# Kernel tuning notes

Hardware: AMD Instinct MI355X
Metric: run time of the kernel (lower is better)

Reference implementation:

```python
"""Hybrid decoder block: parallel short gated convolution + differential attention (ALiBi),
merged by per-channel sigmoid gates (Griffin-style), followed by a squared-ReLU MLP.

Inputs:  x (BATCH, SEQ, D_MODEL) float32 plus per-layer parameters stacked on a leading DEPTH axis.
Output:  (BATCH, SEQ, D_MODEL) float32.
"""
import math
import jax, jax.numpy as jnp
from jax import lax
import numpy as np

D_MODEL = 1024
BATCH = 4
SEQ = 4096
DEPTH = 1

CONV_WIDTH = D_MODEL // 2
CONV_K = 3
DIFF_HEADS = 4
DIFF_HEAD_DIM = 64
DIFF_V_DIM = 2 * DIFF_HEAD_DIM
DIFF_WIDTH = DIFF_HEADS * DIFF_V_DIM
N_BRANCHES = 2
IN_COLS = 3 * CONV_WIDTH + 3 * DIFF_WIDTH + N_BRANCHES * D_MODEL
D_FF = 4 * D_MODEL
Q_BLOCK = 128
RMS_EPS = 1e-6


def rmsnorm(x, g):
    xf = x.astype(jnp.float32)
    y = xf * lax.rsqrt(jnp.mean(xf * xf, axis=-1, keepdims=True) + RMS_EPS)
    return (y * g.astype(jnp.float32)).astype(x.dtype)


def alibi_slopes(n_heads):
    return np.array([2.0 ** (-8.0 * (h + 1) / n_heads) for h in range(n_heads)], dtype=np.float32)


def lambda_init_fn(layer_idx):
    return 0.8 - 0.6 * math.exp(-0.3 * layer_idx)


def short_gated_conv(b_gate, c_gate, v, conv_w):
    h = c_gate * v
    hp = jnp.pad(h, ((0, 0), (CONV_K - 1, 0), (0, 0)))
    S = h.shape[1]
    conv = (conv_w[0] * hp[:, 0:S] + conv_w[1] * hp[:, 1:S + 1] + conv_w[2] * hp[:, 2:S + 2])
    return b_gate * conv


def diff_attention(q, k, v, lam, slopes):
    Bsz, S, H = q.shape[0], q.shape[1], q.shape[2]
    nb = S // Q_BLOCK
    scale = DIFF_HEAD_DIM ** -0.5
    q_blocks = q.reshape(Bsz, nb, Q_BLOCK, H, 2, DIFF_HEAD_DIM).transpose(1, 0, 2, 3, 4, 5)
    starts = jnp.arange(nb, dtype=jnp.int32) * Q_BLOCK
    kpos = jnp.arange(S, dtype=jnp.int32)
    slopes_f = jnp.asarray(slopes, dtype=jnp.float32)

    def one_block(args):
        qb, start = args
        s = jnp.einsum('bqhcd,bkhcd->bhcqk', qb, k).astype(jnp.float32) * scale
        qpos = start + jnp.arange(Q_BLOCK, dtype=jnp.int32)
        dist = (qpos[:, None] - kpos[None, :])
        bias = -slopes_f[:, None, None, None] * dist.astype(jnp.float32)[None, None]
        s = jnp.where(dist >= 0, s + bias, -jnp.inf)
        p = jax.nn.softmax(s, axis=-1)
        a = p[:, :, 0] - lam * p[:, :, 1]
        return jnp.einsum('bhqk,bkhv->bqhv', a.astype(v.dtype), v)

    o = lax.map(one_block, (q_blocks, starts))
    return o.transpose(1, 0, 2, 3, 4).reshape(Bsz, S, H, DIFF_V_DIM)


def setup_inputs(seed: int = 0) -> dict:
    key = jax.random.key(seed)
    ks = jax.random.split(key, 20)
    f32 = jnp.float32
    nrm = lambda k, shape, s: (jax.random.normal(k, shape, f32) * s)
    gain = lambda k, shape: 1.0 + 0.05 * jax.random.normal(k, shape, f32)
    return {
        "x": jax.random.normal(ks[0], (BATCH, SEQ, D_MODEL), f32),
        "norm_mix_g": gain(ks[1], (DEPTH, D_MODEL)),
        "w_in": nrm(ks[2], (DEPTH, D_MODEL, IN_COLS), D_MODEL ** -0.5),
        "b_gate": nrm(ks[3], (DEPTH, N_BRANCHES * D_MODEL), 0.02),
        "conv_w": nrm(ks[4], (DEPTH, CONV_K, CONV_WIDTH), CONV_K ** -0.5),
        "lambda_q1": nrm(ks[5], (DEPTH, DIFF_HEAD_DIM), 0.1),
        "lambda_k1": nrm(ks[6], (DEPTH, DIFF_HEAD_DIM), 0.1),
        "lambda_q2": nrm(ks[7], (DEPTH, DIFF_HEAD_DIM), 0.1),
        "lambda_k2": nrm(ks[8], (DEPTH, DIFF_HEAD_DIM), 0.1),
        "subln_g": gain(ks[9], (DEPTH, DIFF_V_DIM)),
        "w_a_out": nrm(ks[10], (DEPTH, CONV_WIDTH, D_MODEL), CONV_WIDTH ** -0.5),
        "w_b_out": nrm(ks[11], (DEPTH, DIFF_WIDTH, D_MODEL), DIFF_WIDTH ** -0.5),
        "w_o": nrm(ks[12], (DEPTH, D_MODEL, D_MODEL), D_MODEL ** -0.5),
        "norm_mlp_g": gain(ks[13], (DEPTH, D_MODEL)),
        "w_mlp_in": nrm(ks[14], (DEPTH, D_MODEL, D_FF), D_MODEL ** -0.5),
        "w_mlp_out": nrm(ks[15], (DEPTH, D_FF, D_MODEL), D_FF ** -0.5),
        "norm_final_g": gain(ks[16], (D_MODEL,)),
    }


def reference(x, norm_mix_g, w_in, b_gate, conv_w, lambda_q1, lambda_k1, lambda_q2, lambda_k2,
              subln_g, w_a_out, w_b_out, w_o, norm_mlp_g, w_mlp_in, w_mlp_out, norm_final_g):
    Bsz, S, _ = x.shape
    slopes = alibi_slopes(DIFF_HEADS)
    c0 = CONV_WIDTH
    q0 = 3 * CONV_WIDTH
    g0 = q0 + 3 * DIFF_WIDTH
    for l in range(DEPTH):
        xn = rmsnorm(x, norm_mix_g[l])
        u = xn @ w_in[l]
        b_g, c_g, v_a = u[..., 0:c0], u[..., c0:2 * c0], u[..., 2 * c0:3 * c0]
        q = u[..., q0:q0 + DIFF_WIDTH].reshape(Bsz, S, DIFF_HEADS, 2, DIFF_HEAD_DIM)
        k = u[..., q0 + DIFF_WIDTH:q0 + 2 * DIFF_WIDTH].reshape(Bsz, S, DIFF_HEADS, 2, DIFF_HEAD_DIM)
        v = u[..., q0 + 2 * DIFF_WIDTH:g0].reshape(Bsz, S, DIFF_HEADS, DIFF_V_DIM)
        gates = jax.nn.sigmoid((u[..., g0:] + b_gate[l]).astype(jnp.float32)).astype(x.dtype)
        g_a, g_b = gates[..., :D_MODEL], gates[..., D_MODEL:]

        y_a = short_gated_conv(b_g, c_g, v_a, conv_w[l]) @ w_a_out[l]

        lam_init = lambda_init_fn(l)
        lam = (jnp.exp(jnp.sum(lambda_q1[l].astype(jnp.float32) * lambda_k1[l].astype(jnp.float32)))
               - jnp.exp(jnp.sum(lambda_q2[l].astype(jnp.float32) * lambda_k2[l].astype(jnp.float32)))
               + lam_init)
        o = diff_attention(q, k, v, lam, slopes)
        o = rmsnorm(o, subln_g[l]) * (1.0 - lam_init)
        y_b = o.reshape(Bsz, S, DIFF_WIDTH) @ w_b_out[l]

        x = x + (g_a * y_a + g_b * y_b) @ w_o[l]

        h = rmsnorm(x, norm_mlp_g[l]) @ w_mlp_in[l]
        x = x + jnp.square(jax.nn.relu(h)) @ w_mlp_out[l]
    return rmsnorm(x, norm_final_g)
```

## Files before the change

kernel.hip:

```cpp
#include <hip/hip_runtime.h>
#include <hip/hip_cooperative_groups.h>
#include <cstdio>
#include <cstdint>
#include <cmath>
namespace cg = cooperative_groups;
namespace pg8 {
#define PG8_LAS __attribute__((address_space(3)))
typedef unsigned short bf16_t;
typedef short bf16x8 __attribute__((ext_vector_type(8)));
typedef float f32x4 __attribute__((ext_vector_type(4)));
typedef unsigned u32x4 __attribute__((ext_vector_type(4)));
constexpr int BM = 256, BK = 64, HALF = 128, HTB = HALF * BK * 2  , STAGE_BYTES = 8 * HTB, NXCD = 8, WGM = 8;

__host__ __device__ __forceinline__ int lds_byte(int r, int c) { const int st = (r >> 4) * 2 + (c >> 5), rr = r & 15, cc = c & 31, ob = rr * 64 + cc * 2; return st * 1024 + (ob ^ (((ob >> 9) & 1) << 5)); }
__host__ __device__ __forceinline__ void stage_rc(int b, int& R, int& C) { const int st = b / 1024, sb = b % 1024, swz = sb ^ (((sb >> 9) & 1) << 5); R = (st >> 1) * 16 + swz / 64; C = (st & 1) * 32 + (swz % 64) / 2; }
__host__ __device__ __forceinline__ int perm32(int rho) { const int n = rho >> 4, i = rho & 15; return 8 * (i >> 2) + 4 * n + (i & 3); }

struct Unit { int pm, pn; };
struct Gemm { const bf16_t* A; const bf16_t* Bt; int M, N, K; };

struct StaticOrder {
    int nM, nN, nwg, G, c;
    __host__ __device__ void init(int M, int N, int G_, int c_) { nM = M / BM; nN = N / BM; nwg = nM * nN; G = G_; c = c_; }
    __host__ __device__ bool next(int i, Unit& u) const {
        const long L = (long)i * G + c; if (L >= nwg) return false;
        int wgid = (int)L; { const int q = nwg / NXCD, r = nwg % NXCD, xcd = wgid % NXCD, off = wgid / NXCD; wgid = (xcd < r ? xcd * (q + 1) : r * (q + 1) + (xcd - r) * q) + off; }
        const int nig = WGM * nN, gid = wgid / nig, fm = gid * WGM, gsz = (nM - fm) < WGM ? (nM - fm) : WGM;
        u.pm = fm + ((wgid % nig) % gsz); u.pn = (wgid % nig) / gsz; return true;
    }
    __device__ __forceinline__ void a_ready(const Unit&) const {}
    __device__ __forceinline__ void done(const Unit&) const {}
};

__device__ __forceinline__ unsigned cvt_pk_bf16(float lo, float hi) { unsigned r; asm volatile("v_cvt_pk_bf16_f32 %0, %1, %2" : "=v"(r) : "v"(lo), "v"(hi)); return r; }
__device__ __forceinline__ float bf_lo(unsigned w) { return __uint_as_float(w << 16); }
__device__ __forceinline__ float bf_hi(unsigned w) { return __uint_as_float(w & 0xffff0000u); }
__device__ __forceinline__ float sigmoidf_fast(float v) { return __builtin_amdgcn_rcpf(1.0f + __builtin_amdgcn_exp2f(-1.4426950408889634f * v)); }

struct EpiIn {
    static constexpr bool PERM = true, AFTER_DRAIN = false, CARRY = false;
    bf16_t* UA; bf16_t* UQ; bf16_t* GT; const float* bgate; float qscale;
    __device__ __forceinline__ void operator()(const f32x4 (&acc)[2][2][4][2], const Unit& u, int wr, int wc, int fr, int fq) const {
        const int row0 = u.pm * BM + wr * 64 + fr; const int ct = u.pn * BM;
        bf16_t* base; int colt, ldc, mode;
        if (ct < 1536) { base = UA; colt = ct; ldc = 1536; mode = 0; }
        else if (ct < 3072) { base = UQ; colt = ct - 1536; ldc = 1536; mode = (ct < 2048) ? 1 : 0; }
        else { base = GT; colt = ct - 3072; ldc = 2048; mode = 2; }
        const int col0 = colt + wc * 32 + 8 * fq;
        f32x4 bv[2][2];
#pragma unroll
        for (int bj = 0; bj < 2; ++bj)
#pragma unroll
            for (int n = 0; n < 2; ++n) bv[bj][n] = (mode == 2) ? *(const f32x4*)(bgate + col0 + bj * HALF + 4 * n) : (f32x4){0.f, 0.f, 0.f, 0.f};
        const float sc = (mode == 1) ? qscale : 1.0f;
#pragma unroll
        for (int ai = 0; ai < 2; ++ai)
#pragma unroll
            for (int m = 0; m < 4; ++m) { bf16_t* rowp = base + (size_t)(row0 + ai * HALF + m * 16) * ldc + col0;
#pragma unroll
                for (int bj = 0; bj < 2; ++bj) { f32x4 v0 = acc[ai][bj][m][0] + bv[bj][0], v1 = acc[ai][bj][m][1] + bv[bj][1];
                    if (mode == 2) {
#pragma unroll
                        for (int e = 0; e < 4; ++e) { v0[e] = sigmoidf_fast(v0[e]); v1[e] = sigmoidf_fast(v1[e]); }
                    }
                    v0 = v0 * sc; v1 = v1 * sc; u32x4 w; w.x = cvt_pk_bf16(v0[0], v0[1]); w.y = cvt_pk_bf16(v0[2], v0[3]); w.z = cvt_pk_bf16(v1[0], v1[1]); w.w = cvt_pk_bf16(v1[2], v1[3]);
                    *(u32x4*)(rowp + bj * HALF) = w; } }
    }
};

template <bool FIRST> struct EpiGate {
    static constexpr bool PERM = true, AFTER_DRAIN = false, CARRY = false;
    const bf16_t* GT; const bf16_t* Tin; bf16_t* O;
    __device__ __forceinline__ void operator()(const f32x4 (&acc)[2][2][4][2], const Unit& u, int wr, int wc, int fr, int fq) const {
        const int row0 = u.pm * BM + wr * 64 + fr; const int col0 = u.pn * BM + wc * 32 + 8 * fq;
#pragma unroll
        for (int ai = 0; ai < 2; ++ai)
#pragma unroll
            for (int m = 0; m < 4; ++m) { const size_t row = (size_t)(row0 + ai * HALF + m * 16);
#pragma unroll
                for (int bj = 0; bj < 2; ++bj) {
                    const u32x4 g = *(const u32x4*)(GT + row * 2048 + (FIRST ? 0 : 1024) + col0 + bj * HALF);
                    f32x4 v0 = acc[ai][bj][m][0], v1 = acc[ai][bj][m][1];
                    v0[0] *= bf_lo(g.x); v0[1] *= bf_hi(g.x); v0[2] *= bf_lo(g.y); v0[3] *= bf_hi(g.y);
                    v1[0] *= bf_lo(g.z); v1[1] *= bf_hi(g.z); v1[2] *= bf_lo(g.w); v1[3] *= bf_hi(g.w);
                    if (!FIRST) { const u32x4 t = *(const u32x4*)(Tin + row * 1024 + col0 + bj * HALF);
                        v0[0] += bf_lo(t.x); v0[1] += bf_hi(t.x); v0[2] += bf_lo(t.y); v0[3] += bf_hi(t.y);
                        v1[0] += bf_lo(t.z); v1[1] += bf_hi(t.z); v1[2] += bf_lo(t.w); v1[3] += bf_hi(t.w); }
                    u32x4 w; w.x = cvt_pk_bf16(v0[0], v0[1]); w.y = cvt_pk_bf16(v0[2], v0[3]); w.z = cvt_pk_bf16(v1[0], v1[1]); w.w = cvt_pk_bf16(v1[2], v1[3]);
                    *(u32x4*)(O + row * 1024 + col0 + bj * HALF) = w; } }
    }
};

template <bool WITH_BF16, bool F32OUT, bool BF16BASE> struct EpiRes {
    static constexpr bool PERM = false, AFTER_DRAIN = false, CARRY = false;
    const float* base; const bf16_t* baseb; float* out; bf16_t* ob; float* rowss;
    __device__ __forceinline__ void operator()(const f32x4 (&acc)[2][2][4][2], const Unit& u, int wr, int wc, int fr, int fq) const {
        typedef unsigned u32x2v __attribute__((ext_vector_type(2)));
        const int row0 = u.pm * BM + wr * 64 + fr; const int col0 = u.pn * BM + wc * 32 + 4 * fq;
#pragma unroll
        for (int ai = 0; ai < 2; ++ai)
#pragma unroll
            for (int m = 0; m < 4; ++m) { const int row = row0 + ai * HALF + m * 16; const size_t off = (size_t)row * 1024 + col0; float ss = 0.f;
#pragma unroll
                for (int bj = 0; bj < 2; ++bj)
#pragma unroll
                    for (int n = 0; n < 2; ++n) { f32x4 bs;
                        if (BF16BASE) { const u32x2v t = *(const u32x2v*)(baseb + off + bj * HALF + n * 16); bs = (f32x4){bf_lo(t.x), bf_hi(t.x), bf_lo(t.y), bf_hi(t.y)}; }
                        else bs = *(const f32x4*)(base + off + bj * HALF + n * 16);
                        const f32x4 v = bs + acc[ai][bj][m][n];
                        if (F32OUT) *(f32x4*)(out + off + bj * HALF + n * 16) = v;
                        ss += (v[0] * v[0] + v[1] * v[1]) + (v[2] * v[2] + v[3] * v[3]);
                        if (WITH_BF16) { u32x2v w; w.x = cvt_pk_bf16(v[0], v[1]); w.y = cvt_pk_bf16(v[2], v[3]); *(u32x2v*)(ob + off + bj * HALF + n * 16) = w; } }
                ss += __shfl_xor(ss, 16); ss += __shfl_xor(ss, 32);
                if (fq == 0) atomicAdd(rowss + row, ss); }
    }
};

struct EpiMlp {
    static constexpr bool PERM = true, AFTER_DRAIN = false, CARRY = false;
    bf16_t* O; const float* rowss; float eps;
    __device__ __forceinline__ void operator()(const f32x4 (&acc)[2][2][4][2], const Unit& u, int wr, int wc, int fr, int fq) const {
        const int row0 = u.pm * BM + wr * 64 + fr; const int col0 = u.pn * BM + wc * 32 + 8 * fq;
#pragma unroll
        for (int ai = 0; ai < 2; ++ai)
#pragma unroll
            for (int m = 0; m < 4; ++m) { const int row = row0 + ai * HALF + m * 16; const float rs = __builtin_amdgcn_rsqf(rowss[row] * (1.0f / 1024.0f) + eps);
                bf16_t* rowp = O + (size_t)row * 4096 + col0;
#pragma unroll
                for (int bj = 0; bj < 2; ++bj) { f32x4 v0 = acc[ai][bj][m][0] * rs, v1 = acc[ai][bj][m][1] * rs;
#pragma unroll
                    for (int e = 0; e < 4; ++e) { const float a = fmaxf(v0[e], 0.f), b = fmaxf(v1[e], 0.f); v0[e] = a * a; v1[e] = b * b; }
                    u32x4 w; w.x = cvt_pk_bf16(v0[0], v0[1]); w.y = cvt_pk_bf16(v0[2], v0[3]); w.z = cvt_pk_bf16(v1[0], v1[1]); w.w = cvt_pk_bf16(v1[2], v1[3]);
                    *(u32x4*)(rowp + bj * HALF) = w; } }
    }
};

struct EpiFinal {
    static constexpr bool PERM = false, AFTER_DRAIN = false, CARRY = false;
    const bf16_t* base; float* out; float* rowss; unsigned* cnt; const float* gfin; float eps;
    __device__ __forceinline__ void operator()(f32x4 (&acc)[2][2][4][2], const Unit& u, int wr, int wc, int fr, int fq) const {
        const int row0 = u.pm * BM + wr * 64 + fr; const int col0 = u.pn * BM + wc * 32 + 4 * fq;
#pragma unroll
        for (int ai = 0; ai < 2; ++ai)
#pragma unroll
            for (int m = 0; m < 4; ++m) { const int row = row0 + ai * HALF + m * 16; const size_t off = (size_t)row * 1024 + col0; float ss = 0.f;
#pragma unroll
                for (int bj = 0; bj < 2; ++bj)
#pragma unroll
                    for (int n = 0; n < 2; ++n) { typedef unsigned u32x2v __attribute__((ext_vector_type(2))); const u32x2v t = *(const u32x2v*)(base + off + bj * HALF + n * 16);
                        const f32x4 v = (f32x4){bf_lo(t.x), bf_hi(t.x), bf_lo(t.y), bf_hi(t.y)} + acc[ai][bj][m][n];
                        acc[ai][bj][m][n] = v; ss += (v[0] * v[0] + v[1] * v[1]) + (v[2] * v[2] + v[3] * v[3]); }
                ss += __shfl_xor(ss, 16); ss += __shfl_xor(ss, 32);
                if (fq == 0) __hip_atomic_store(rowss + (size_t)row * 16 + u.pn * 4 + wc, ss, __ATOMIC_RELAXED, __HIP_MEMORY_SCOPE_AGENT); }
        asm volatile("s_waitcnt vmcnt(0)" ::: "memory");
        unsigned* c = cnt + 64 * u.pm;
        if ((threadIdx.x & 63) == 0) __hip_atomic_fetch_add(c, 1u, __ATOMIC_RELAXED, __HIP_MEMORY_SCOPE_AGENT);
        { unsigned sp = 0;
          while ((unsigned)__builtin_amdgcn_readfirstlane(__hip_atomic_load(c, __ATOMIC_RELAXED, __HIP_MEMORY_SCOPE_AGENT)) < 32u) { __builtin_amdgcn_s_sleep(2); if (++sp > (1u << 22)) break; } }
        asm volatile("" ::: "memory");
#pragma unroll
        for (int ai = 0; ai < 2; ++ai)
#pragma unroll
            for (int m = 0; m < 4; ++m) { const int row = row0 + ai * HALF + m * 16; const size_t off = (size_t)row * 1024 + col0;
                float tot = 0.f;
#pragma unroll
                for (int e = 0; e < 4; ++e) tot += __hip_atomic_load(rowss + (size_t)row * 16 + 4 * fq + e, __ATOMIC_RELAXED, __HIP_MEMORY_SCOPE_AGENT);
                tot += __shfl_xor(tot, 16); tot += __shfl_xor(tot, 32);
                const float rs = __builtin_amdgcn_rsqf(tot * (1.0f / 1024.0f) + eps);
#pragma unroll
                for (int bj = 0; bj < 2; ++bj)
#pragma unroll
                    for (int n = 0; n < 2; ++n) { const f32x4 g = *(const f32x4*)(gfin + col0 + bj * HALF + n * 16);
                        *(f32x4*)(out + off + bj * HALF + n * 16) = acc[ai][bj][m][n] * rs * g; } }
    }
};

struct EpiGatePair {
    static constexpr bool PERM = true, AFTER_DRAIN = false, CARRY = true;
    const bf16_t* GT; bf16_t* O;
    __device__ __forceinline__ void operator()(f32x4 (&acc)[2][2][4][2], const Unit& u, int wr, int wc, int fr, int fq) const {
        const bool second = (u.pm >= 64);
        const int row0 = (u.pm & 63) * BM + wr * 64 + fr; const int col0 = (u.pn & 3) * BM + wc * 32 + 8 * fq;
#pragma unroll
        for (int ai = 0; ai < 2; ++ai)
#pragma unroll
            for (int m = 0; m < 4; ++m) { const size_t row = (size_t)(row0 + ai * HALF + m * 16);
// ... 131 lines not shown
    if constexpr (!ALIGN_EPI) { if (wr == 0) PG8_BAR; }
    PG8_BAR;
    if constexpr (Epi::AFTER_DRAIN) { E.fused(acc, cur, wr, wc, fr, fq, lds, wid, lane); S.done(cur); }
#undef PG8_SA
#undef PG8_SB
#undef PG8_STAGE
#undef PG8_LDA
#undef PG8_LDB
#undef PG8_MMA
#undef PG8_WAIT_V
#undef PG8_WAIT_L
#undef PG8_BAR
#undef PG8_SCHED
}
}

constexpr int NWAVES = 8;
constexpr int BATCH = 4, SEQ = 4096, D = 1024, M = BATCH * SEQ, NIN = 5120, FF = 4096, CW = 512, DW = 512, NH = 4;
constexpr float RMS_EPS = 1e-6f;
constexpr float LOG2E = 1.4426950408889634f;
#ifndef MK_N_LAUNCHES
#define MK_N_LAUNCHES 1
#endif
constexpr int N_PHASES = 8;
#ifndef PROBE_P2_PART
#define PROBE_P2_PART 3
#endif
#ifndef PROBE_DUP_MASK
#define PROBE_DUP_MASK 0
#endif
#define REPS(k) (1 + ((PROBE_DUP_MASK >> (k)) & 1))

constexpr size_t MiB = 1u << 20;
constexpr size_t WS_RSS1 = 0, WS_RSS2 = 65536;
constexpr size_t WS_BAR = 131072, WS_CNT = WS_BAR + 16384, WS_BAR_BYTES = 49152;
constexpr size_t WS_WIN = 1 * MiB;
constexpr size_t WS_WA = 11 * MiB, WS_WB = 12 * MiB;
constexpr size_t WS_WO = 13 * MiB;
constexpr size_t WS_WMI = 15 * MiB;
constexpr size_t WS_WMO = 23 * MiB;
constexpr size_t WS_SLOT = 31 * MiB;
constexpr size_t WS_XN = 32 * MiB;
constexpr size_t WS_UA = 64 * MiB;
constexpr size_t WS_UQ = 112 * MiB;
constexpr size_t WS_GT = 160 * MiB;
constexpr size_t WS_CA = 224 * MiB;
constexpr size_t WS_ON = 240 * MiB;
constexpr size_t WS_MB = 64 * MiB;
constexpr size_t WS_TB = 96 * MiB;
constexpr size_t WS_HB = 64 * MiB;
constexpr size_t WS_END = 256 * MiB;

constexpr int RING_BYTES = 131072;
constexpr int LDS_BYTES = 147456;

#define GAS __attribute__((address_space(1)))
#define LAS __attribute__((address_space(3)))
typedef unsigned short bf16;
typedef unsigned v4u __attribute__((ext_vector_type(4)));
typedef unsigned v2u __attribute__((ext_vector_type(2)));
typedef float f32x4 __attribute__((ext_vector_type(4)));
typedef float f32x16 __attribute__((ext_vector_type(16)));
typedef short bf16x8 __attribute__((ext_vector_type(8)));
typedef short s16x4 __attribute__((ext_vector_type(4)));
#define LDS_WAIT() asm volatile("s_waitcnt lgkmcnt(0)" ::: "memory")
__device__ __forceinline__ unsigned f2bf(float f) { unsigned u = __builtin_bit_cast(unsigned, f); return (u + 0x7fffu + ((u >> 16) & 1u)) >> 16; }
__device__ __forceinline__ unsigned pk2(float lo, float hi) { return f2bf(lo) | (f2bf(hi) << 16); }
__device__ __forceinline__ float bflo(unsigned w) { return __uint_as_float(w << 16); }
__device__ __forceinline__ float bfhi(unsigned w) { return __uint_as_float(w & 0xffff0000u); }
__device__ __forceinline__ float wave_sum(float v) {
#pragma unroll
    for (int o = 1; o < 64; o <<= 1) v += __shfl_xor(v, o);
    return v;
}

__device__ __forceinline__ void p0_transpose_item(const float* W, const float* gain, int K, int N, bf16* WT, LAS float* scr, int item, int lane) {
    const int nblk = N / 32, kb = item / nblk, nb = item % nblk, k0 = 64 * kb, n0 = 32 * nb;
    float wv_[32];
#pragma unroll
    for (int i = 0; i < 32; ++i) { const int kk = 2 * i + (lane >> 5); wv_[i] = W[(size_t)(k0 + kk) * N + n0 + (lane & 31)]; }
    if (gain) {
#pragma unroll
        for (int i = 0; i < 32; ++i) wv_[i] *= gain[k0 + 2 * i + (lane >> 5)];
    }
#pragma unroll
    for (int i = 0; i < 32; ++i) { const int kk = 2 * i + (lane >> 5); scr[kk * 33 + (lane & 31)] = wv_[i]; }
    LDS_WAIT(); asm volatile("" ::: "memory");
    const int c = lane & 7;
#pragma unroll
    for (int j = 0; j < 4; ++j) { const int n = (lane >> 3) + 8 * j; const LAS float* s = scr + (8 * c) * 33 + n;
        v4u o; o.x = pk2(s[0 * 33], s[1 * 33]); o.y = pk2(s[2 * 33], s[3 * 33]); o.z = pk2(s[4 * 33], s[5 * 33]); o.w = pk2(s[6 * 33], s[7 * 33]);
        *(GAS v4u*)(WT + (size_t)(n0 + n) * K + k0 + 8 * c) = o; }
    LDS_WAIT(); asm volatile("" ::: "memory");
}
__device__ __forceinline__ void rms_row_to_bf16(const float* xrow, const float* g, bf16* orow, int lane) {
    const GAS f32x4* xr = (const GAS f32x4*)xrow + lane; const GAS f32x4* gr = (const GAS f32x4*)g + lane;
    f32x4 v[4]; float s2 = 0.f;
#pragma unroll
    for (int j = 0; j < 4; ++j) { v[j] = xr[64 * j]; s2 += (v[j].x * v[j].x + v[j].y * v[j].y) + (v[j].z * v[j].z + v[j].w * v[j].w); }
    const float rstd = 1.f / sqrtf(wave_sum(s2) * (1.f / D) + RMS_EPS);
    GAS unsigned long long* o8 = (GAS unsigned long long*)orow + lane;
#pragma unroll
    for (int j = 0; j < 4; ++j) { const f32x4 gg = gr[64 * j];
        o8[64 * j] = (unsigned long long)pk2(v[j].x * rstd * gg.x, v[j].y * rstd * gg.y) | ((unsigned long long)pk2(v[j].z * rstd * gg.z, v[j].w * rstd * gg.w) << 32); }
}

__device__ __forceinline__ void rms_2rows_to_bf16(const float* xa, const float* xb, const float* g, bf16* oa, bf16* ob, int lane) {
    const GAS f32x4* xra = (const GAS f32x4*)xa + lane; const GAS f32x4* xrb = (const GAS f32x4*)xb + lane; const GAS f32x4* gr = (const GAS f32x4*)g + lane;
    f32x4 va[4], vb[4]; float sa = 0.f, sb = 0.f;
#pragma unroll
    for (int j = 0; j < 4; ++j) { va[j] = xra[64 * j]; vb[j] = xrb[64 * j]; }
#pragma unroll
    for (int j = 0; j < 4; ++j) { sa += (va[j].x * va[j].x + va[j].y * va[j].y) + (va[j].z * va[j].z + va[j].w * va[j].w); sb += (vb[j].x * vb[j].x + vb[j].y * vb[j].y) + (vb[j].z * vb[j].z + vb[j].w * vb[j].w); }
    const float ra = 1.f / sqrtf(wave_sum(sa) * (1.f / D) + RMS_EPS), rb = 1.f / sqrtf(wave_sum(sb) * (1.f / D) + RMS_EPS);
    GAS unsigned long long* o8a = (GAS unsigned long long*)oa + lane; GAS unsigned long long* o8b = (GAS unsigned long long*)ob + lane;
#pragma unroll
    for (int j = 0; j < 4; ++j) { const f32x4 gg = gr[64 * j];
        o8a[64 * j] = (unsigned long long)pk2(va[j].x * ra * gg.x, va[j].y * ra * gg.y) | ((unsigned long long)pk2(va[j].z * ra * gg.z, va[j].w * ra * gg.w) << 32);
        o8b[64 * j] = (unsigned long long)pk2(vb[j].x * rb * gg.x, vb[j].y * rb * gg.y) | ((unsigned long long)pk2(vb[j].z * rb * gg.z, vb[j].w * rb * gg.w) << 32); }
}

namespace att {
constexpr int PITCH = 1536;
constexpr int KROW = 128, VROW = 256;
constexpr int K0_OFF = 0, K1_OFF = 8192, V_OFF = 16384, STAGE = 32768;
static_assert(4 * STAGE <= RING_BYTES, "attention LDS map");
__device__ __forceinline__ void glds16(const void* gsrc, unsigned lds_dst) { unsigned keep;
    asm volatile("s_mov_b32 %0, m0\n\ts_mov_b32 m0, %2\n\ts_nop 0\n\tglobal_load_lds_dwordx4 %1, off\n\ts_mov_b32 m0, %0" : "=&s"(keep) : "v"(gsrc), "s"(lds_dst) : "memory"); }
__device__ __forceinline__ int crow(int r, int hi) { return (r & 3) + 8 * (r >> 2) + 4 * hi; }
__device__ __forceinline__ unsigned cvtpk(float lo, float hi) { unsigned r; asm volatile("v_cvt_pk_bf16_f32 %0, %1, %2" : "=v"(r) : "v"(lo), "v"(hi)); return r; }
__device__ __forceinline__ float max3f(float a, float b, float c) { float r; asm("v_max3_f32 %0, %1, %2, %3" : "=v"(r) : "v"(a), "v"(b), "v"(c)); return r; }
__device__ __forceinline__ s16x4 vtr(LAS const unsigned char* p) { return __builtin_bit_cast(s16x4, __builtin_amdgcn_ds_read_tr16_b64_v4i16((LAS s16x4*)p)); }

__device__ __forceinline__ void unit(int b, int h, int qb, const bf16* UQ, bf16* ON, const float* subg, float lam, LAS unsigned char* lds) {
    const int tid = threadIdx.x, lane = tid & 63, r32 = lane & 31, hi = lane >> 5;
    const int wid = __builtin_amdgcn_readfirstlane(tid >> 6), c = wid >> 2, w = wid & 3;
    const size_t seq0 = (size_t)b * SEQ;
    const int qw0 = 128 * qb + 32 * w, qpos = qw0 + r32;
    const float slope2 = exp2f(-2.0f * (float)(h + 1)) * LOG2E;
    int lanel = lane; asm volatile("" : "+v"(lanel));
    const int krow = 8 * wid + (lanel >> 3), kch = (lanel & 7) ^ ((krow >> 1) & 7);
    const bf16* gk = UQ + (seq0 + krow) * PITCH + 512 + h * 128 + kch * 8;
    const int vrow0 = 8 * wid + (lanel >> 4), vrow1 = vrow0 + 4;
    const int vch0 = (lanel & 15) ^ ((((vrow0 & 3) << 2)) | ((vrow0 >> 2) & 3)), vch1 = (lanel & 15) ^ ((((vrow1 & 3) << 2)) | ((vrow1 >> 2) & 3));
    const bf16* gv0 = UQ + (seq0 + vrow0) * PITCH + 1024 + h * 128 + vch0 * 8;
    const bf16* gv1 = UQ + (seq0 + vrow1) * PITCH + 1024 + h * 128 + vch1 * 8;
    const unsigned ldsb = (unsigned)(size_t)lds;
    const unsigned dk = ldsb + wid * 1024, dv = ldsb + V_OFF + wid * 2048;
#define DMA_TILE(tt) do { const size_t go_ = (size_t)(tt) * 64 * PITCH; const unsigned so_ = (unsigned)(((tt) & 3) * STAGE); \
        glds16(gk + go_, (unsigned)__builtin_amdgcn_readfirstlane(dk + so_ + K0_OFF)); glds16(gk + go_ + 64, (unsigned)__builtin_amdgcn_readfirstlane(dk + so_ + K1_OFF)); \
        glds16(gv0 + go_, (unsigned)__builtin_amdgcn_readfirstlane(dv + so_)); glds16(gv1 + go_, (unsigned)__builtin_amdgcn_readfirstlane(dv + so_ + 1024)); } while (0)
    const int NT = 2 * (qb + 1);
    DMA_TILE(0); DMA_TILE(1); if (NT > 2) DMA_TILE(2);
    LAS const unsigned char* kbase = lds + (c ? K1_OFF : K0_OFF) + r32 * KROW;
    const int kg = (r32 >> 1) & 7;
    int koff[4];
#pragma unroll
    for (int s = 0; s < 4; ++s) koff[s] = (((2 * s + hi) ^ kg) * 16);
    const int gi = lane & 15, vq = gi >> 2, vp = gi & 3, vdh = (lane >> 4) & 1;
    LAS const unsigned char* vb[4][2];
#pragma unroll
    for (int db = 0; db < 4; ++db)
#pragma unroll
        for (int sec = 0; sec < 2; ++sec)
            vb[db][sec] = lds + V_OFF + 256 * (4 * hi + vq) + 16 * ((((db ^ vq) & 3) << 2) | (((2 * vdh + (vp >> 1)) ^ ((hi + 2 * sec) & 3)) & 3)) + 8 * (vp & 1);
    bf16x8 qf[4];
    { const bf16* qp = UQ + (seq0 + qpos) * PITCH + h * 128 + c * 64 + hi * 8;
#pragma unroll
      for (int s = 0; s < 4; ++s) qf[s] = *(const bf16x8*)(qp + 16 * s); }
    asm volatile("" : "+v"(qf[0]), "+v"(qf[1]), "+v"(qf[2]), "+v"(qf[3]));
    f32x16 o[4];
#pragma unroll
    for (int db = 0; db < 4; ++db)
#pragma unroll
        for (int r = 0; r < 16; ++r) o[db][r] = 0.f;
    float mref = 0.f, lrun = 0.f;
    constexpr float THR = 60.0f;
#define VREAD(dst, kk) do { _Pragma("unroll") for (int db_ = 0; db_ < 4; ++db_) { \
        const s16x4 lo_ = vtr(vb[db_][0] + boff + 256 * 16 * (kk)), hh_ = vtr(vb[db_][1] + boff + 256 * (16 * (kk) + 8)); dst[db_] = (bf16x8){lo_[0], lo_[1], lo_[2], lo_[3], hh_[0], hh_[1], hh_[2], hh_[3]}; } } while (0)
#define MMA4(vv, pp) do { _Pragma("unroll") for (int db_ = 0; db_ < 4; ++db_) o[db_] = __builtin_amdgcn_mfma_f32_32x32x16_bf16(vv[db_], pp, o[db_], 0, 0, 0); } while (0)
#define SB() __builtin_amdgcn_sched_barrier(0)
    asm volatile("s_waitcnt vmcnt(0) lgkmcnt(0)\n\ts_barrier" ::: "memory");
    for (int t = 0; t < NT; ++t) {
        const int boff = (t & 3) * STAGE;
        if (t + 3 < NT) DMA_TILE(t + 3);
        const int kt0 = 64 * t;
        if (kt0 <= qw0 + 31) {
            f32x16 p0, p1;
            { const float base0 = fmaf(slope2, (float)(kt0 - qpos + 4 * hi), -mref), base1 = base0 + 32.0f * slope2;
#pragma unroll
              for (int r = 0; r < 16; ++r) { const float cr = (float)((r & 3) + 8 * (r >> 2)); p0[r] = fmaf(slope2, cr, base0); p1[r] = fmaf(slope2, cr, base1); } }
#pragma unroll
            for (int s = 0; s < 4; ++s) {
                const bf16x8 k0f = *(LAS const bf16x8*)(kbase + boff + koff[s]);
                const bf16x8 k1f = *(LAS const bf16x8*)(kbase + boff + 32 * KROW + koff[s]);
                p0 = __builtin_amdgcn_mfma_f32_32x32x16_bf16(k0f, qf[s], p0, 0, 0, 0);
                p1 = __builtin_amdgcn_mfma_f32_32x32x16_bf16(k1f, qf[s], p1, 0, 0, 0);
            }
            bf16x8 vA[4], vB[4];
            VREAD(vA, 0); SB();
            if (kt0 + 63 > qw0) {
#pragma unroll
                for (int r = 0; r < 16; ++r) { const int kv = kt0 + crow(r, hi); if (kv > qpos) p0[r] = -INFINITY; if (kv + 32 > qpos) p1[r] = -INFINITY; }
            }
            asm volatile("s_nop 15\n\ts_nop 3" : "+v"(p0), "+v"(p1));
            float mx = max3f(p0[0], p1[0], p0[1]), mx2 = max3f(p1[1], p0[2], p1[2]);
#pragma unroll
            for (int r = 3; r < 15; r += 2) { mx = max3f(mx, p0[r], p1[r]); mx2 = max3f(mx2, p0[r + 1], p1[r + 1]); }
            mx = max3f(mx, p0[15], p1[15]);
            mx = max3f(mx, mx2, __shfl_xor(fmaxf(mx, mx2), 32));
            if (t == 0 || __any(mx > THR)) {
                const float dl = (t == 0) ? mx : fmaxf(mx, 0.f);
                mref += dl;
                const float f = (t == 0) ? 1.0f : __builtin_amdgcn_exp2f(-dl);
                lrun *= f;
#pragma unroll
                for (int r = 0; r < 16; ++r) { p0[r] -= dl; p1[r] -= dl; }
#pragma unroll
                for (int db = 0; db < 4; ++db)
#pragma unroll
                    for (int r = 0; r < 16; ++r) o[db][r] *= f;
            }
            float ls = 0.f;
#pragma unroll
            for (int r = 0; r < 16; ++r) { p0[r] = __builtin_amdgcn_exp2f(p0[r]); p1[r] = __builtin_amdgcn_exp2f(p1[r]); ls += p0[r] + p1[r]; }
            lrun += ls;
            bf16x8 pa[4];
            { v4u x;
              x.x = cvtpk(p0[0], p0[1]); x.y = cvtpk(p0[2], p0[3]); x.z = cvtpk(p0[4], p0[5]); x.w = cvtpk(p0[6], p0[7]); pa[0] = __builtin_bit_cast(bf16x8, x);
              x.x = cvtpk(p0[8], p0[9]); x.y = cvtpk(p0[10], p0[11]); x.z = cvtpk(p0[12], p0[13]); x.w = cvtpk(p0[14], p0[15]); pa[1] = __builtin_bit_cast(bf16x8, x);
              x.x = cvtpk(p1[0], p1[1]); x.y = cvtpk(p1[2], p1[3]); x.z = cvtpk(p1[4], p1[5]); x.w = cvtpk(p1[6], p1[7]); pa[2] = __builtin_bit_cast(bf16x8, x);
              x.x = cvtpk(p1[8], p1[9]); x.y = cvtpk(p1[10], p1[11]); x.z = cvtpk(p1[12], p1[13]); x.w = cvtpk(p1[14], p1[15]); pa[3] = __builtin_bit_cast(bf16x8, x); }
            SB(); VREAD(vB, 1); SB(); MMA4(vA, pa[0]);
            SB(); VREAD(vA, 2); SB(); MMA4(vB, pa[1]);
            SB(); VREAD(vB, 3); SB(); MMA4(vA, pa[2]);
            SB(); MMA4(vB, pa[3]); SB();
        }
        if (t + 3 < NT) asm volatile("s_waitcnt vmcnt(8) lgkmcnt(0)\n\ts_barrier" ::: "memory");
        else if (t + 2 < NT) asm volatile("s_waitcnt vmcnt(4) lgkmcnt(0)\n\ts_barrier" ::: "memory");
        else asm volatile("s_waitcnt vmcnt(0) lgkmcnt(0)\n\ts_barrier" ::: "memory");
    }
#undef DMA_TILE
#undef VREAD
#undef MMA4
#undef SB
    lrun += __shfl_xor(lrun, 32);
    const float inv = 1.0f / lrun;
    LAS float* X = (LAS float*)lds;
    if (c == 1) {
        const float sc = inv * lam;
#pragma unroll
        for (int db = 0; db < 4; ++db)
#pragma unroll
            for (int r = 0; r < 16; ++r) X[(w * 64 + db * 16 + r) * 64 + lane] = o[db][r] * sc;
    }
    __syncthreads();
    if (c == 0) {
        float ss = 0.f;
#pragma unroll
        for (int db = 0; db < 4; ++db)
#pragma unroll
            for (int r = 0; r < 16; ++r) { const float d = o[db][r] * inv - X[(w * 64 + db * 16 + r) * 64 + lane]; o[db][r] = d; ss += d * d; }
        ss += __shfl_xor(ss, 32);
        const float rs = 0.8f / sqrtf(ss * (1.0f / 128.0f) + RMS_EPS);
        bf16* orow = ON + (seq0 + qpos) * DW + h * 128;
        f32x4 gsub[4][4];
#pragma unroll
        for (int db = 0; db < 4; ++db)
#pragma unroll
            for (int rg = 0; rg < 4; ++rg) gsub[db][rg] = *(const f32x4*)(subg + 32 * db + 8 * rg + 4 * hi);
        asm volatile("" ::: "memory");
#pragma unroll
        for (int db = 0; db < 4; ++db)
#pragma unroll
            for (int rg = 0; rg < 4; ++rg) { const int d0 = 32 * db + 8 * rg + 4 * hi; const f32x4 g = gsub[db][rg];
                v2u wv2; wv2.x = pk2(o[db][4 * rg] * rs * g.x, o[db][4 * rg + 1] * rs * g.y); wv2.y = pk2(o[db][4 * rg + 2] * rs * g.z, o[db][4 * rg + 3] * rs * g.w);
                *(v2u*)(orow + d0) = wv2; }
    }
    __syncthreads();
}
}

#define XB_TMO      128
#define XB_XCNT(j)  (256  + 64 * (j))
#define XB_XSUB(j)  (1280 + 64 * (j))
#define XB_XGEN(j)  (2304 + 64 * (j))
#define XB_TOP      3328
#define XB_TOPGEN   3392
#define XCD_BAR_WORDS 3456
#define XB_SPIN_CAP (1u << 18)

__device__ __forceinline__ unsigned xb_ld(unsigned* p)              { return __hip_atomic_load(p, __ATOMIC_RELAXED, __HIP_MEMORY_SCOPE_AGENT); }
__device__ __forceinline__ unsigned xb_add(unsigned* p, unsigned v) { return __hip_atomic_fetch_add(p, v, __ATOMIC_RELAXED, __HIP_MEMORY_SCOPE_AGENT); }
__device__ __forceinline__ unsigned xb_xcc_id() { return (unsigned)__builtin_amdgcn_s_getreg((3 << 11) | 20) & 0xFu; }
#define XB_SPIN(cond, bar) do { unsigned _sp = 0; while (cond) { __builtin_amdgcn_s_sleep(1); \
// ... 23 lines not shown
    nloc = mine > 0u ? mine : 1u; nx = cnt > 0u ? cnt : 1u;
}

__device__ __forceinline__ void xcd_barrier(const XcdBarrier& b) {
    asm volatile("s_waitcnt vmcnt(0)" ::: "memory");
    __syncthreads();
    if (threadIdx.x == 0) {
        unsigned* bar = b.bar;
        __builtin_amdgcn_s_waitcnt(0);
        unsigned nloc = b.st[0], nx = b.st[1];
        if (nloc == 0u) { xcd_barrier_complete(bar, b.x, nloc, nx); b.st[0] = nloc; b.st[1] = nx; }
        const unsigned old = xb_add(&bar[XB_XSUB(b.x)], 1u);
        const unsigned gen = old / nloc;
        if (old + 1u == (gen + 1u) * nloc) {
            __builtin_amdgcn_fence(__ATOMIC_RELEASE, "agent");
            asm volatile("s_waitcnt vmcnt(0)" ::: "memory");
            const unsigned og = xb_add(&bar[XB_TOP], 1u);
            const unsigned tg = og / nx;
            if (og + 1u == (tg + 1u) * nx) xb_add(&bar[XB_TOPGEN], 1u);
            else XB_SPIN(xb_ld(&bar[XB_TOPGEN]) == tg, bar);
            __builtin_amdgcn_fence(__ATOMIC_ACQUIRE, "agent");
            xb_add(&bar[XB_XGEN(b.x)], 1u);
            asm volatile("s_waitcnt vmcnt(0)" ::: "memory");
        } else {
            XB_SPIN(xb_ld(&bar[XB_XGEN(b.x)]) == gen, bar);
            __builtin_amdgcn_fence(__ATOMIC_ACQUIRE, "agent");
            asm volatile("s_waitcnt vmcnt(0)" ::: "memory");
        }
    }
    __syncthreads();
}

struct Args { const float* in[17]; float* out; unsigned char* ws; int ph_lo, ph_hi; };
static_assert(sizeof(Args) == 17 * 8 + 8 + 8 + 8, "Args has no padding");

__global__ void __launch_bounds__(NWAVES * 64, 2) fwd_kernel(Args args) {
    extern __shared__ __attribute__((aligned(16))) unsigned char lds_raw[];
    LAS unsigned char* lds = (LAS unsigned char*)lds_raw;
    cg::grid_group grid = cg::this_grid();
    const int tid = threadIdx.x, lane = tid & 63, wave = __builtin_amdgcn_readfirstlane(tid >> 6);
    const int G = gridDim.x, bx = blockIdx.x;
    const int vcu = (G % 8 == 0) ? (bx % 8) * (G / 8) + bx / 8 : bx;
    unsigned char* ws = args.ws;
    const float* x = args.in[0]; const float* norm_mix_g = args.in[1]; const float* w_in = args.in[2]; const float* b_gate = args.in[3]; const float* conv_w = args.in[4];
    const float* lq1 = args.in[5]; const float* lk1 = args.in[6]; const float* lq2 = args.in[7]; const float* lk2 = args.in[8]; const float* subln_g = args.in[9];
    const float* w_a_out = args.in[10]; const float* w_b_out = args.in[11]; const float* w_o = args.in[12]; const float* norm_mlp_g = args.in[13];
    const float* w_mlp_in = args.in[14]; const float* w_mlp_out = args.in[15]; const float* norm_final_g = args.in[16];
    float* out = args.out;
    float* rss1 = (float*)(ws + WS_RSS1); float* rss2 = (float*)(ws + WS_RSS2);
    bf16 *Win = (bf16*)(ws + WS_WIN), *Wa = (bf16*)(ws + WS_WA), *Wb = (bf16*)(ws + WS_WB), *Wo = (bf16*)(ws + WS_WO), *Wmi = (bf16*)(ws + WS_WMI), *Wmo = (bf16*)(ws + WS_WMO);
    bf16 *XN = (bf16*)(ws + WS_XN), *UA = (bf16*)(ws + WS_UA), *UQ = (bf16*)(ws + WS_UQ), *GT = (bf16*)(ws + WS_GT), *CA = (bf16*)(ws + WS_CA), *ON = (bf16*)(ws + WS_ON);
    bf16 *MB = (bf16*)(ws + WS_MB), *TB = (bf16*)(ws + WS_TB), *HB = (bf16*)(ws + WS_HB);
    const int lo = args.ph_lo, hi = args.ph_hi;
    volatile LAS unsigned* MISC = (volatile LAS unsigned*)(lds + RING_BYTES + 512);
    if (tid < 2) MISC[tid] = 0u;
    __syncthreads();
    if (args.ph_lo < 0) grid.sync();
    const XcdBarrier bar = xcd_barrier_post((unsigned*)(ws + WS_BAR), MISC);
#define IN(k) (lo <= (k) && (k) < hi)
#define SEAM(k) do { if (IN(k) && IN((k) + 1)) { xcd_barrier(bar); } } while (0)

    if (IN(0)) _Pragma("unroll") for (int rep_ = 0; rep_ < REPS(0); ++rep_) {
        if (rep_) grid.sync();
        LAS float* scr = (LAS float*)(lds + wave * 16384);
        const int gw = vcu * NWAVES + wave, NGW = G * NWAVES;
        constexpr int I_IN = (D / 64) * (NIN / 32), I_A = (CW / 64) * (D / 32), I_B = I_A, I_O = (D / 64) * (D / 32), I_MI = (D / 64) * (FF / 32), I_MO = (FF / 64) * (D / 32);
        constexpr int NITEMS = I_IN + I_A + I_B + I_O + I_MI + I_MO;
        for (int it = gw; it < NITEMS; it += NGW) {
            int r = it;
            if (r < I_IN) { p0_transpose_item(w_in, nullptr, D, NIN, Win, scr, r, lane); continue; } r -= I_IN;
            if (r < I_A) { p0_transpose_item(w_a_out, nullptr, CW, D, Wa, scr, r, lane); continue; } r -= I_A;
            if (r < I_B) { p0_transpose_item(w_b_out, nullptr, DW, D, Wb, scr, r, lane); continue; } r -= I_B;
            if (r < I_O) { p0_transpose_item(w_o, nullptr, D, D, Wo, scr, r, lane); continue; } r -= I_O;
            if (r < I_MI) { p0_transpose_item(w_mlp_in, norm_mlp_g, D, FF, Wmi, scr, r, lane); continue; } r -= I_MI;
            p0_transpose_item(w_mlp_out, nullptr, FF, D, Wmo, scr, r, lane);
        }
        for (int m = gw; m < M; m += 2 * NGW) {
            if (m + NGW < M) rms_2rows_to_bf16(x + (size_t)m * D, x + (size_t)(m + NGW) * D, norm_mix_g, XN + (size_t)m * D, XN + (size_t)(m + NGW) * D, lane);
            else rms_row_to_bf16(x + (size_t)m * D, norm_mix_g, XN + (size_t)m * D, lane);
        }
        for (int i = bx * (NWAVES * 64) + tid; i < M; i += G * NWAVES * 64) { rss1[i] = 0.f; rss2[i] = 0.f; }
    }
    SEAM(0);

    if (IN(1)) _Pragma("unroll") for (int rep_ = 0; rep_ < REPS(1); ++rep_) {
        if (rep_) grid.sync();
        pg8::Gemm g{XN, Win, M, NIN, D}; pg8::StaticOrder S; S.init(M, NIN, G, bx);
        pg8::EpiIn E{UA, UQ, GT, b_gate, 0.125f * LOG2E};
        pg8::gemm_phase<pg8::EpiIn, pg8::StaticOrder, true, true>(lds, g, S, E);
    }
    SEAM(1);

    if (IN(2)) _Pragma("unroll") for (int rep_ = 0; rep_ < REPS(2); ++rep_) {
        if (rep_) grid.sync();
        float lam;
        { const float a = wave_sum(lq1[lane] * lk1[lane]), b2 = wave_sum(lq2[lane] * lk2[lane]); lam = expf(a) - expf(b2) + 0.2f; }
        if (rep_ == 0 || (PROBE_P2_PART & 1)) for (int p = vcu; p < 256; p += G) {
            const int bh = p >> 4, s = p & 15;
            att::unit(bh >> 2, bh & 3, 31 - s, UQ, ON, subln_g, lam, lds);
            att::unit(bh >> 2, bh & 3, s, UQ, ON, subln_g, lam, lds);
        }
        if (rep_ == 0 || (PROBE_P2_PART & 2)) for (int grp = (bx * (NWAVES * 64) + tid) >> 6; grp < M / 8; grp += (G * NWAVES * 64) >> 6) {
            const int t0 = grp * 8, ch = (tid & 63) * 8, ts0 = t0 & (SEQ - 1);
            const bf16* row = UA + (size_t)t0 * 1536 + ch;
            f32x4 wa[3], wb[3];
#pragma unroll
            for (int k = 0; k < 3; ++k) { wa[k] = *(const f32x4*)(conv_w + k * 512 + ch); wb[k] = *(const f32x4*)(conv_w + k * 512 + ch + 4); }
// ... 100 lines not shown
```

Baseline: 710.5 us.

## Register-staged K/V prefetch with padded LDS, and bpermute-transposed epilogue stores

The attention loop stops using global_load_lds DMA into swizzled LDS and instead prefetches K/V tiles into registers, then writes them into LDS rows padded to 144/320 bytes. The LDS ring grows to match, barriers now happen only every other tile, and the MFMA/V-read interleave is pinned with sched_group_barrier. Separately, the input-projection and MLP epilogues shuffle each 16-byte output fragment across lanes with ds_bpermute so that stores become more contiguous per row. The cost is more VGPRs, extra LDS traffic for the shuffles, and a larger LDS footprint that may reduce occupancy.

```diff
diff --git a/kernel.hip b/kernel.hip
--- a/kernel.hip
+++ b/kernel.hip
@@ -37,6 +37,14 @@
 __device__ __forceinline__ float bf_hi(unsigned w) { return __uint_as_float(w & 0xffff0000u); }
 __device__ __forceinline__ float sigmoidf_fast(float v) { return __builtin_amdgcn_rcpf(1.0f + __builtin_amdgcn_exp2f(-1.4426950408889634f * v)); }
 
+
+__device__ __forceinline__ u32x4 xpose16(u32x4 w, int srcaddr) {
+    u32x4 r;
+    r.x = (unsigned)__builtin_amdgcn_ds_bpermute(srcaddr, (int)w.x); r.y = (unsigned)__builtin_amdgcn_ds_bpermute(srcaddr, (int)w.y);
+    r.z = (unsigned)__builtin_amdgcn_ds_bpermute(srcaddr, (int)w.z); r.w = (unsigned)__builtin_amdgcn_ds_bpermute(srcaddr, (int)w.w);
+    return r;
+}
+
 struct EpiIn {
     static constexpr bool PERM = true, AFTER_DRAIN = false, CARRY = false;
     bf16_t* UA; bf16_t* UQ; bf16_t* GT; const float* bgate; float qscale;
@@ -47,6 +55,8 @@
         else if (ct < 3072) { base = UQ; colt = ct - 1536; ldc = 1536; mode = (ct < 2048) ? 1 : 0; }
         else { base = GT; colt = ct - 3072; ldc = 2048; mode = 2; }
         const int col0 = colt + wc * 32 + 8 * fq;
+        const int ln = threadIdx.x & 63, sfr = ln >> 2, sfq = ln & 3, srca = (sfr + 16 * sfq) * 4;
+        const int srow0 = u.pm * BM + wr * 64 + sfr, scol0 = colt + wc * 32 + 8 * sfq;
         f32x4 bv[2][2];
 #pragma unroll
         for (int bj = 0; bj < 2; ++bj)
@@ -56,7 +66,7 @@
 #pragma unroll
         for (int ai = 0; ai < 2; ++ai)
 #pragma unroll
-            for (int m = 0; m < 4; ++m) { bf16_t* rowp = base + (size_t)(row0 + ai * HALF + m * 16) * ldc + col0;
+            for (int m = 0; m < 4; ++m) { bf16_t* rowp = base + (size_t)(srow0 + ai * HALF + m * 16) * ldc + scol0;
 #pragma unroll
                 for (int bj = 0; bj < 2; ++bj) { f32x4 v0 = acc[ai][bj][m][0] + bv[bj][0], v1 = acc[ai][bj][m][1] + bv[bj][1];
                     if (mode == 2) {
@@ -64,7 +74,7 @@
                         for (int e = 0; e < 4; ++e) { v0[e] = sigmoidf_fast(v0[e]); v1[e] = sigmoidf_fast(v1[e]); }
                     }
                     v0 = v0 * sc; v1 = v1 * sc; u32x4 w; w.x = cvt_pk_bf16(v0[0], v0[1]); w.y = cvt_pk_bf16(v0[2], v0[3]); w.z = cvt_pk_bf16(v1[0], v1[1]); w.w = cvt_pk_bf16(v1[2], v1[3]);
-                    *(u32x4*)(rowp + bj * HALF) = w; } }
+                    *(u32x4*)(rowp + bj * HALF) = xpose16(w, srca); } }
     }
 };
 
@@ -121,17 +131,19 @@
     bf16_t* O; const float* rowss; float eps;
     __device__ __forceinline__ void operator()(const f32x4 (&acc)[2][2][4][2], const Unit& u, int wr, int wc, int fr, int fq) const {
         const int row0 = u.pm * BM + wr * 64 + fr; const int col0 = u.pn * BM + wc * 32 + 8 * fq;
+        const int ln = threadIdx.x & 63, sfr = ln >> 2, sfq = ln & 3, srca = (sfr + 16 * sfq) * 4;
+        const int srow0 = u.pm * BM + wr * 64 + sfr, scol0 = u.pn * BM + wc * 32 + 8 * sfq;
 #pragma unroll
         for (int ai = 0; ai < 2; ++ai)
 #pragma unroll
             for (int m = 0; m < 4; ++m) { const int row = row0 + ai * HALF + m * 16; const float rs = __builtin_amdgcn_rsqf(rowss[row] * (1.0f / 1024.0f) + eps);
-                bf16_t* rowp = O + (size_t)row * 4096 + col0;
+                bf16_t* rowp = O + (size_t)(srow0 + ai * HALF + m * 16) * 4096 + scol0;
 #pragma unroll
                 for (int bj = 0; bj < 2; ++bj) { f32x4 v0 = acc[ai][bj][m][0] * rs, v1 = acc[ai][bj][m][1] * rs;
 #pragma unroll
                     for (int e = 0; e < 4; ++e) { const float a = fmaxf(v0[e], 0.f), b = fmaxf(v1[e], 0.f); v0[e] = a * a; v1[e] = b * b; }
                     u32x4 w; w.x = cvt_pk_bf16(v0[0], v0[1]); w.y = cvt_pk_bf16(v0[2], v0[3]); w.z = cvt_pk_bf16(v1[0], v1[1]); w.w = cvt_pk_bf16(v1[2], v1[3]);
-                    *(u32x4*)(rowp + bj * HALF) = w; } }
+                    *(u32x4*)(rowp + bj * HALF) = xpose16(w, srca); } }
     }
 };
 
@@ -369,7 +381,8 @@
 constexpr size_t WS_END = 256 * MiB;
 
 constexpr int RING_BYTES = 131072;
-constexpr int LDS_BYTES = 147456;
+constexpr int ATT_LDS = 4 * 38912;
+constexpr int LDS_BYTES = ATT_LDS + 1024;
 
 #define GAS __attribute__((address_space(1)))
 #define LAS __attribute__((address_space(3)))
@@ -439,11 +452,9 @@
 
 namespace att {
 constexpr int PITCH = 1536;
-constexpr int KROW = 128, VROW = 256;
-constexpr int K0_OFF = 0, K1_OFF = 8192, V_OFF = 16384, STAGE = 32768;
-static_assert(4 * STAGE <= RING_BYTES, "attention LDS map");
-__device__ __forceinline__ void glds16(const void* gsrc, unsigned lds_dst) { unsigned keep;
-    asm volatile("s_mov_b32 %0, m0\n\ts_mov_b32 m0, %2\n\ts_nop 0\n\tglobal_load_lds_dwordx4 %1, off\n\ts_mov_b32 m0, %0" : "=&s"(keep) : "v"(gsrc), "s"(lds_dst) : "memory"); }
+constexpr int KROW = 144, VROW = 320;
+constexpr int K0_OFF = 0, K1_OFF = 64 * KROW, V_OFF = 2 * 64 * KROW, STAGE = V_OFF + 64 * VROW;
+static_assert(4 * STAGE == ATT_LDS && 65536 <= 2 * STAGE, "attention LDS map");
 __device__ __forceinline__ int crow(int r, int hi) { return (r & 3) + 8 * (r >> 2) + 4 * hi; }
 __device__ __forceinline__ unsigned cvtpk(float lo, float hi) { unsigned r; asm volatile("v_cvt_pk_bf16_f32 %0, %1, %2" : "=v"(r) : "v"(lo), "v"(hi)); return r; }
 __device__ __forceinline__ float max3f(float a, float b, float c) { float r; asm("v_max3_f32 %0, %1, %2, %3" : "=v"(r) : "v"(a), "v"(b), "v"(c)); return r; }
@@ -455,32 +466,14 @@
     const size_t seq0 = (size_t)b * SEQ;
     const int qw0 = 128 * qb + 32 * w, qpos = qw0 + r32;
     const float slope2 = exp2f(-2.0f * (float)(h + 1)) * LOG2E;
-    int lanel = lane; asm volatile("" : "+v"(lanel));
-    const int krow = 8 * wid + (lanel >> 3), kch = (lanel & 7) ^ ((krow >> 1) & 7);
+    int tidl = tid; asm volatile("" : "+v"(tidl));
+    const int krow = tidl >> 3, kch = tidl & 7, vrow = tidl >> 4, vch = tidl & 15;
     const bf16* gk = UQ + (seq0 + krow) * PITCH + 512 + h * 128 + kch * 8;
-    const int vrow0 = 8 * wid + (lanel >> 4), vrow1 = vrow0 + 4;
-    const int vch0 = (lanel & 15) ^ ((((vrow0 & 3) << 2)) | ((vrow0 >> 2) & 3)), vch1 = (lanel & 15) ^ ((((vrow1 & 3) << 2)) | ((vrow1 >> 2) & 3));
-    const bf16* gv0 = UQ + (seq0 + vrow0) * PITCH + 1024 + h * 128 + vch0 * 8;
-    const bf16* gv1 = UQ + (seq0 + vrow1) * PITCH + 1024 + h * 128 + vch1 * 8;
-    const unsigned ldsb = (unsigned)(size_t)lds;
-    const unsigned dk = ldsb + wid * 1024, dv = ldsb + V_OFF + wid * 2048;
-#define DMA_TILE(tt) do { const size_t go_ = (size_t)(tt) * 64 * PITCH; const unsigned so_ = (unsigned)(((tt) & 3) * STAGE); \
-        glds16(gk + go_, (unsigned)__builtin_amdgcn_readfirstlane(dk + so_ + K0_OFF)); glds16(gk + go_ + 64, (unsigned)__builtin_amdgcn_readfirstlane(dk + so_ + K1_OFF)); \
-        glds16(gv0 + go_, (unsigned)__builtin_amdgcn_readfirstlane(dv + so_)); glds16(gv1 + go_, (unsigned)__builtin_amdgcn_readfirstlane(dv + so_ + 1024)); } while (0)
-    const int NT = 2 * (qb + 1);
-    DMA_TILE(0); DMA_TILE(1); if (NT > 2) DMA_TILE(2);
-    LAS const unsigned char* kbase = lds + (c ? K1_OFF : K0_OFF) + r32 * KROW;
-    const int kg = (r32 >> 1) & 7;
-    int koff[4];
-#pragma unroll
-    for (int s = 0; s < 4; ++s) koff[s] = (((2 * s + hi) ^ kg) * 16);
-    const int gi = lane & 15, vq = gi >> 2, vp = gi & 3, vdh = (lane >> 4) & 1;
-    LAS const unsigned char* vb[4][2];
-#pragma unroll
-    for (int db = 0; db < 4; ++db)
-#pragma unroll
-        for (int sec = 0; sec < 2; ++sec)
-            vb[db][sec] = lds + V_OFF + 256 * (4 * hi + vq) + 16 * ((((db ^ vq) & 3) << 2) | (((2 * vdh + (vp >> 1)) ^ ((hi + 2 * sec) & 3)) & 3)) + 8 * (vp & 1);
+    const bf16* gv = UQ + (seq0 + vrow) * PITCH + 1024 + h * 128 + vch * 8;
+    const unsigned wk = krow * KROW + kch * 16, wv = V_OFF + vrow * VROW + vch * 16;
+    LAS const unsigned char* kbase = lds + (c ? K1_OFF : K0_OFF) + r32 * KROW + hi * 16;
+    const int gi = lane & 15;
+    LAS const unsigned char* vbase = lds + V_OFF + (4 * hi + (gi >> 2)) * VROW + (16 * ((lane >> 4) & 1) + 4 * (gi & 3)) * 2;
     bf16x8 qf[4];
     { const bf16* qp = UQ + (seq0 + qpos) * PITCH + h * 128 + c * 64 + hi * 8;
 #pragma unroll
@@ -493,14 +486,25 @@
         for (int r = 0; r < 16; ++r) o[db][r] = 0.f;
     float mref = 0.f, lrun = 0.f;
     constexpr float THR = 60.0f;
-#define VREAD(dst, kk) do { _Pragma("unroll") for (int db_ = 0; db_ < 4; ++db_) { \
-        const s16x4 lo_ = vtr(vb[db_][0] + boff + 256 * 16 * (kk)), hh_ = vtr(vb[db_][1] + boff + 256 * (16 * (kk) + 8)); dst[db_] = (bf16x8){lo_[0], lo_[1], lo_[2], lo_[3], hh_[0], hh_[1], hh_[2], hh_[3]}; } } while (0)
+    const int NT = 2 * (qb + 1);
+    v4u sk0, sk1, sv0, sv1;
+    sk0 = *(const v4u*)gk; sk1 = *(const v4u*)(gk + 64); sv0 = *(const v4u*)gv; sv1 = *(const v4u*)(gv + 32 * PITCH);
+    *(LAS v4u*)(lds + K0_OFF + wk) = sk0; *(LAS v4u*)(lds + K1_OFF + wk) = sk1; *(LAS v4u*)(lds + wv) = sv0; *(LAS v4u*)(lds + wv + 32 * VROW) = sv1;
+    asm volatile("" : "+v"(qf[0]), "+v"(qf[1]), "+v"(qf[2]), "+v"(qf[3]));
+    { const size_t go = (size_t)64 * PITCH; sk0 = *(const v4u*)(gk + go); sk1 = *(const v4u*)(gk + go + 64); sv0 = *(const v4u*)(gv + go); sv1 = *(const v4u*)(gv + go + 32 * PITCH); }
+    *(LAS v4u*)(lds + STAGE + K0_OFF + wk) = sk0; *(LAS v4u*)(lds + STAGE + K1_OFF + wk) = sk1; *(LAS v4u*)(lds + STAGE + wv) = sv0; *(LAS v4u*)(lds + STAGE + wv + 32 * VROW) = sv1;
+    if (NT > 2) { const size_t go = (size_t)128 * PITCH; sk0 = *(const v4u*)(gk + go); sk1 = *(const v4u*)(gk + go + 64); sv0 = *(const v4u*)(gv + go); sv1 = *(const v4u*)(gv + go + 32 * PITCH); }
+    asm volatile("s_waitcnt lgkmcnt(0)\n\ts_barrier" ::: "memory");
+#define VREAD(dst, kk) do { _Pragma("unroll") for (int db_ = 0; db_ < 4; ++db_) { LAS const unsigned char* vp_ = vbase + boff + (16 * (kk)) * VROW + db_ * 64; \
+        const s16x4 lo_ = vtr(vp_), hh_ = vtr(vp_ + 8 * VROW); dst[db_] = (bf16x8){lo_[0], lo_[1], lo_[2], lo_[3], hh_[0], hh_[1], hh_[2], hh_[3]}; } } while (0)
 #define MMA4(vv, pp) do { _Pragma("unroll") for (int db_ = 0; db_ < 4; ++db_) o[db_] = __builtin_amdgcn_mfma_f32_32x32x16_bf16(vv[db_], pp, o[db_], 0, 0, 0); } while (0)
 #define SB() __builtin_amdgcn_sched_barrier(0)
-    asm volatile("s_waitcnt vmcnt(0) lgkmcnt(0)\n\ts_barrier" ::: "memory");
     for (int t = 0; t < NT; ++t) {
         const int boff = (t & 3) * STAGE;
-        if (t + 3 < NT) DMA_TILE(t + 3);
+        if (t + 2 < NT) { const int nb = ((t + 2) & 3) * STAGE;
+            *(LAS v4u*)(lds + nb + K0_OFF + wk) = sk0; *(LAS v4u*)(lds + nb + K1_OFF + wk) = sk1; *(LAS v4u*)(lds + nb + wv) = sv0; *(LAS v4u*)(lds + nb + wv + 32 * VROW) = sv1; }
+        if (t + 3 < NT) { const size_t go = (size_t)(t + 3) * 64 * PITCH;
+            sk0 = *(const v4u*)(gk + go); sk1 = *(const v4u*)(gk + go + 64); sv0 = *(const v4u*)(gv + go); sv1 = *(const v4u*)(gv + go + 32 * PITCH); }
         const int kt0 = 64 * t;
         if (kt0 <= qw0 + 31) {
             f32x16 p0, p1;
@@ -509,8 +513,8 @@
               for (int r = 0; r < 16; ++r) { const float cr = (float)((r & 3) + 8 * (r >> 2)); p0[r] = fmaf(slope2, cr, base0); p1[r] = fmaf(slope2, cr, base1); } }
 #pragma unroll
             for (int s = 0; s < 4; ++s) {
-                const bf16x8 k0f = *(LAS const bf16x8*)(kbase + boff + koff[s]);
-                const bf16x8 k1f = *(LAS const bf16x8*)(kbase + boff + 32 * KROW + koff[s]);
+                const bf16x8 k0f = *(LAS const bf16x8*)(kbase + boff + s * 32);
+                const bf16x8 k1f = *(LAS const bf16x8*)(kbase + boff + 32 * KROW + s * 32);
                 p0 = __builtin_amdgcn_mfma_f32_32x32x16_bf16(k0f, qf[s], p0, 0, 0, 0);
                 p1 = __builtin_amdgcn_mfma_f32_32x32x16_bf16(k1f, qf[s], p1, 0, 0, 0);
             }
@@ -548,16 +552,14 @@
               x.x = cvtpk(p0[8], p0[9]); x.y = cvtpk(p0[10], p0[11]); x.z = cvtpk(p0[12], p0[13]); x.w = cvtpk(p0[14], p0[15]); pa[1] = __builtin_bit_cast(bf16x8, x);
               x.x = cvtpk(p1[0], p1[1]); x.y = cvtpk(p1[2], p1[3]); x.z = cvtpk(p1[4], p1[5]); x.w = cvtpk(p1[6], p1[7]); pa[2] = __builtin_bit_cast(bf16x8, x);
               x.x = cvtpk(p1[8], p1[9]); x.y = cvtpk(p1[10], p1[11]); x.z = cvtpk(p1[12], p1[13]); x.w = cvtpk(p1[14], p1[15]); pa[3] = __builtin_bit_cast(bf16x8, x); }
-            SB(); VREAD(vB, 1); SB(); MMA4(vA, pa[0]);
-            SB(); VREAD(vA, 2); SB(); MMA4(vB, pa[1]);
-            SB(); VREAD(vB, 3); SB(); MMA4(vA, pa[2]);
-            SB(); MMA4(vB, pa[3]); SB();
+            SB(); VREAD(vB, 1); MMA4(vA, pa[0]); VREAD(vA, 2); MMA4(vB, pa[1]); VREAD(vB, 3); MMA4(vA, pa[2]); MMA4(vB, pa[3]);
+#pragma unroll
+            for (int i_ = 0; i_ < 12; ++i_) { __builtin_amdgcn_sched_group_barrier(0x008, 1, 0); __builtin_amdgcn_sched_group_barrier(0x100, 2, 0); }
+            __builtin_amdgcn_sched_group_barrier(0x008, 4, 0);
+            SB();
         }
-        if (t + 3 < NT) asm volatile("s_waitcnt vmcnt(8) lgkmcnt(0)\n\ts_barrier" ::: "memory");
-        else if (t + 2 < NT) asm volatile("s_waitcnt vmcnt(4) lgkmcnt(0)\n\ts_barrier" ::: "memory");
-        else asm volatile("s_waitcnt vmcnt(0) lgkmcnt(0)\n\ts_barrier" ::: "memory");
-    }
-#undef DMA_TILE
+        if (t & 1) asm volatile("s_waitcnt lgkmcnt(0)\n\ts_barrier" ::: "memory");
+    }
 #undef VREAD
 #undef MMA4
 #undef SB
@@ -687,7 +689,7 @@
     bf16 *XN = (bf16*)(ws + WS_XN), *UA = (bf16*)(ws + WS_UA), *UQ = (bf16*)(ws + WS_UQ), *GT = (bf16*)(ws + WS_GT), *CA = (bf16*)(ws + WS_CA), *ON = (bf16*)(ws + WS_ON);
     bf16 *MB = (bf16*)(ws + WS_MB), *TB = (bf16*)(ws + WS_TB), *HB = (bf16*)(ws + WS_HB);
     const int lo = args.ph_lo, hi = args.ph_hi;
-    volatile LAS unsigned* MISC = (volatile LAS unsigned*)(lds + RING_BYTES + 512);
+    volatile LAS unsigned* MISC = (volatile LAS unsigned*)(lds + ATT_LDS + 512);
     if (tid < 2) MISC[tid] = 0u;
     __syncthreads();
     if (args.ph_lo < 0) grid.sync();
```

Result: no change. 702.4 us (-1.1%).
